# Kernel optimization log

Hardware: AMD Instinct MI355X
Metric: run time of the kernel (lower is better)

Reference implementation:

```python
import math
import jax, jax.numpy as jnp
from jax import lax

D_MODEL = 2048
BATCH = 4
SEQ = 2048
DEPTH = 2
DEC_BATCH = 128
DEC_SEQ = 4

N_EVEN = (DEPTH + 1) // 2
N_ODD = DEPTH // 2
PLE_DIM = 256
D_FF = 4 * D_MODEL
CONV_W = 4
CHUNK = 64
LN_EPS = 1e-5
RMS_EPS = 1e-6
DN_ALPHA = (2 * DEPTH) ** 0.25
DN_BETA = (8 * DEPTH) ** -0.25

A_HEADS = D_MODEL // 256
A_DK = 128
A_DV = 128
A_QK = A_HEADS * A_DK
A_V = A_HEADS * A_DV
LRU_W = D_MODEL // 2
B_BLOCKS = 8
B_BW = LRU_W // B_BLOCKS
LRU_C = 8.0
CONV_CH = 2 * A_QK + A_V + LRU_W
PROJ_E = CONV_CH + A_V + LRU_W + 2 * A_HEADS
MIX_E = A_V + LRU_W
C_HEADS = D_MODEL // 256
C_DK = 128
C_DV = 256
C_QK = C_HEADS * C_DK
C_V = C_HEADS * C_DV
PROJ_O = 2 * C_QK + 2 * C_V + 2 * C_HEADS


F32 = jnp.float32


def layer_norm(x, g, b):
    xf = x.astype(F32)
    mu = jnp.mean(xf, -1, keepdims=True)
    var = jnp.mean(jnp.square(xf - mu), -1, keepdims=True)
    return ((xf - mu) * lax.rsqrt(var + LN_EPS) * g.astype(F32) + b.astype(F32)).astype(x.dtype)


def rms_norm(x, w):
    xf = x.astype(F32)
    return xf * lax.rsqrt(jnp.mean(xf * xf, -1, keepdims=True) + RMS_EPS) * w.astype(F32)


def l2_normalize(x):
    xf = x.astype(F32)
    return xf * lax.rsqrt(jnp.sum(xf * xf, -1, keepdims=True) + 1e-6)


def causal_conv(u, buf, w, b):
    T = u.shape[1]
    full = jnp.concatenate([buf.astype(u.dtype), u], axis=1)
    out = sum(full[:, j:j + T] * w[j] for j in range(CONV_W)) + b
    return out, full[:, T:]


def to_chunks(x, L):
    B, T, H = x.shape[:3]
    x = x.reshape((B, T // L, L, H) + x.shape[3:])
    return jnp.moveaxis(x, (1, 3), (0, 2))


def from_chunks(x):
    x = jnp.moveaxis(x, (0, 2), (1, 3))
    B, NC, L, H = x.shape[:4]
    return x.reshape((B, NC * L, H) + x.shape[4:])


def gated_delta_rule(q, k, v, g, beta, s0, L):
    qc, kc, vc = (to_chunks(t.astype(F32), L) for t in (q, k, v))
    gc = jnp.cumsum(to_chunks(g.astype(F32), L), axis=-1)
    bc = to_chunks(beta.astype(F32), L)
    idx = jnp.arange(L)
    tril = idx[:, None] >= idx[None, :]
    decay = jnp.exp(jnp.where(tril, gc[..., :, None] - gc[..., None, :], -jnp.inf))
    kb = kc * bc[..., None]
    m_strict = jnp.where(idx[:, None] > idx[None, :],
                         jnp.einsum('nbhid,nbhjd->nbhij', kb, kc) * decay, 0.0)
    eye = jnp.eye(L, dtype=F32)
    t_inv = lax.linalg.triangular_solve(eye + m_strict, jnp.broadcast_to(eye, m_strict.shape),
                                        left_side=True, lower=True)
    u = jnp.einsum('nbhij,nbhjd->nbhid', t_inv, vc * bc[..., None])
    w = jnp.einsum('nbhij,nbhjd->nbhid', t_inv, kb * jnp.exp(gc)[..., None])
    qk = jnp.einsum('nbhid,nbhjd->nbhij', qc, kc) * decay

    def step(s, xs):
        q_i, k_i, u_i, w_i, qk_i, g_i = xs
        v_new = u_i - jnp.einsum('bhik,bhkv->bhiv', w_i, s)
        o = (jnp.einsum('bhik,bhkv->bhiv', q_i * jnp.exp(g_i)[..., None], s)
             + jnp.einsum('bhij,bhjv->bhiv', qk_i, v_new))
        g_last = g_i[..., -1:]
        s = (s * jnp.exp(g_last)[..., None]
             + jnp.einsum('bhik,bhiv->bhkv', k_i * jnp.exp(g_last - g_i)[..., None], v_new))
        return s, o

    s_fin, o = lax.scan(step, s0.astype(F32), (qc, kc, u, w, qk, gc))
    return from_chunks(o), s_fin


def rg_lru(x, r_pre, i_pre, lam, h0):
    log_a = -LRU_C * jax.nn.sigmoid(r_pre.astype(F32)) * jax.nn.softplus(-lam.astype(F32))
    a = jnp.exp(log_a)
    bx = jnp.sqrt(-jnp.expm1(2.0 * log_a)) * jax.nn.sigmoid(i_pre.astype(F32)) * x.astype(F32)
    bx = bx.at[:, 0].add(a[:, 0] * h0.astype(F32))

    def combine(left, right):
        a1, b1 = left
        a2, b2 = right
        return a1 * a2, a2 * b1 + b2

    _, h = lax.associative_scan(combine, (a, bx), axis=1)
    return h, h[:, -1]


def mlstm_chunked(q, k, v, ig, fg, c0, n0, m0, L):
    qc, kc, vc = (to_chunks(t.astype(F32), L) for t in (q, k, v))
    igc = to_chunks(ig.astype(F32), L)
    bcum = jnp.cumsum(jax.nn.log_sigmoid(to_chunks(fg.astype(F32), L)), axis=-1)
    idx = jnp.arange(L)
    tril = idx[:, None] >= idx[None, :]
    d_intra = jnp.where(tril, bcum[..., :, None] - bcum[..., None, :] + igc[..., None, :], -jnp.inf)
    g_end = bcum[..., -1:] - bcum + igc
    qk = jnp.einsum('nbhtk,nbhsk->nbhts', qc, kc)

    def step(carry, xs):
        c, n, m = carry
        q_i, k_i, v_i, b_i, d_i, ge_i, qk_i = xs
        inter = b_i + m[..., None]
        m_t = jnp.maximum(inter, jnp.max(d_i, -1))
        e = jnp.exp(inter - m_t)
        s = qk_i * jnp.exp(d_i - m_t[..., None])
        num = (e[..., None] * jnp.einsum('bhtk,bhvk->bhtv', q_i, c)
               + jnp.einsum('bhts,bhsv->bhtv', s, v_i))
        den = e * jnp.einsum('bhtk,bhk->bht', q_i, n) + jnp.sum(s, -1)
        h = num / jnp.maximum(jnp.abs(den), jnp.exp(-m_t))[..., None]
        b_last = b_i[..., -1]
        m_new = jnp.maximum(b_last + m, jnp.max(ge_i, -1))
        sc = jnp.exp(b_last + m - m_new)
        w_s = jnp.exp(ge_i - m_new[..., None])
        c = sc[..., None, None] * c + jnp.einsum('bhs,bhsv,bhsk->bhvk', w_s, v_i, k_i)
        n = sc[..., None] * n + jnp.einsum('bhs,bhsk->bhk', w_s, k_i)
        return (c, n, m_new), h

    (c, n, m), h = lax.scan(step, (c0.astype(F32), n0.astype(F32), m0.astype(F32)),
                            (qc, kc, vc, bcum, d_intra, g_end, qk))
    return from_chunks(h), c, n, m


def delta_lru_mixer(x, conv_buf, s_delta, h_lru, w_in, w_conv, b_conv, a_log, dt_bias, norm_w,
                    w_r, b_r, w_i, b_i, lam, w_out, L):
    B, T, _ = x.shape
    proj = x @ w_in
    s1 = CONV_CH
    s2 = s1 + A_V
    s3 = s2 + LRU_W
    s4 = s3 + A_HEADS
    conv_in, z, gate, a_pre, b_pre = jnp.split(proj, [s1, s2, s3, s4], axis=-1)
    conv_out, conv_new = causal_conv(conv_in, conv_buf, w_conv, b_conv)
    q, k, v, xr = jnp.split(conv_out, [A_QK, 2 * A_QK, 2 * A_QK + A_V], axis=-1)
    q = l2_normalize(jax.nn.silu(q).reshape(B, T, A_HEADS, A_DK)) * (A_DK ** -0.5)
    k = l2_normalize(jax.nn.silu(k).reshape(B, T, A_HEADS, A_DK))
    v = jax.nn.silu(v).reshape(B, T, A_HEADS, A_DV)
    g = -jnp.exp(a_log.astype(F32)) * jax.nn.softplus(a_pre.astype(F32) + dt_bias.astype(F32))
    beta = jax.nn.sigmoid(b_pre.astype(F32))
    o, s_new = gated_delta_rule(q, k, v, g, beta, s_delta, L)
    y_a = (rms_norm(o, norm_w) * jax.nn.silu(z.reshape(B, T, A_HEADS, A_DV).astype(F32))).reshape(B, T, A_V)
    xb = xr.reshape(B, T, B_BLOCKS, B_BW)
    r_pre = jnp.einsum('btnc,ncd->btnd', xb, w_r).reshape(B, T, LRU_W) + b_r
    i_pre = jnp.einsum('btnc,ncd->btnd', xb, w_i).reshape(B, T, LRU_W) + b_i
    h, h_last = rg_lru(xr, r_pre, i_pre, lam, h_lru)
    y_b = h * jax.nn.gelu(gate.astype(F32))
    y = jnp.concatenate([y_a, y_b], axis=-1).astype(x.dtype) @ w_out
    return y, conv_new, s_new, h_last


def mlstm_mixer(x, c0, n0, m0, w_in, b_ig, b_fg, norm_w, w_out, L):
    B, T, _ = x.shape
    proj = x @ w_in
    cuts = [C_QK, 2 * C_QK, 2 * C_QK + C_V, 2 * C_QK + 2 * C_V, 2 * C_QK + 2 * C_V + C_HEADS]
    q, k, v, o_pre, ig, fg = jnp.split(proj, cuts, axis=-1)
    q = q.reshape(B, T, C_HEADS, C_DK)
    k = k.reshape(B, T, C_HEADS, C_DK) * (C_DK ** -0.5)
    v = v.reshape(B, T, C_HEADS, C_DV)
    ig = ig.astype(F32) + b_ig.astype(F32)
    fg = fg.astype(F32) + b_fg.astype(F32)
    h, c, n, m = mlstm_chunked(q, k, v, ig, fg, c0, n0, m0, L)
    y = rms_norm(h, norm_w.reshape(C_HEADS, C_DV)) * jax.nn.sigmoid(o_pre.reshape(B, T, C_HEADS, C_DV).astype(F32))
    y = y.reshape(B, T, C_V).astype(x.dtype) @ w_out
    return y, c, n, m


def run_trunk(x, p, conv, delta, lru, mc, mn, mm, W):
    T = x.shape[1]
    L = math.gcd(T, CHUNK)
    conv_o, delta_o, lru_o, mc_o, mn_o, mm_o = [], [], [], [], [], []
    for layer in range(DEPTH):
        j = layer // 2
        if layer % 2 == 0:
            mix, cb, sd, hl = delta_lru_mixer(
                x, conv[j], delta[j], lru[j], W['w_in_e'][j], W['w_conv_e'][j], W['b_conv_e'][j],
                W['a_log_e'][j], W['dt_bias_e'][j], W['delta_norm_e'][j], W['lru_wr_e'][j],
                W['lru_br_e'][j], W['lru_wi_e'][j], W['lru_bi_e'][j], W['lru_lambda_e'][j],
                W['w_out_e'][j], L)
            conv_o.append(cb)
            delta_o.append(sd)
            lru_o.append(hl)
        else:
            mix, c, n, m = mlstm_mixer(
                x, mc[j], mn[j], mm[j], W['w_in_o'][j], W['b_ig_o'][j], W['b_fg_o'][j],
                W['mlstm_norm_o'][j], W['w_out_o'][j], L)
            mc_o.append(c)
            mn_o.append(n)
            mm_o.append(m)
        h = layer_norm(DN_ALPHA * x + mix.astype(x.dtype), W['ln1_g'][layer], W['ln1_b'][layer])
        ff = jnp.square(jax.nn.relu(h @ W['w_up'][layer])) @ W['w_down'][layer]
        h = layer_norm(DN_ALPHA * h + ff, W['ln2_g'][layer], W['ln2_b'][layer])
        gate = jax.nn.sigmoid((h @ W['w_ple_gate'][layer]).astype(F32))
        x = (h.astype(F32) + gate * (p[layer] @ W['w_ple'][layer]).astype(F32)).astype(x.dtype)
    return (x, jnp.stack(conv_o), jnp.stack(delta_o), jnp.stack(lru_o),
            jnp.stack(mc_o), jnp.stack(mn_o), jnp.stack(mm_o))


def setup_inputs(seed: int = 0) -> dict:
    key = jax.random.key(seed)
    ks = iter(jax.random.split(key, 48))

# ... rest of the reference not shown
```

## Files before the change

kernel.hip:

```cpp
#include <hip/hip_runtime.h>
#include <hip/hip_cooperative_groups.h>
#include <cstdio>
#include <cstdint>
namespace cg = cooperative_groups;

#ifndef PROBE_MASK
#define PROBE_MASK 0
#endif
#define PROBE_P (-1)
#define PROBE_SUB 0
#ifndef MK_N_LAUNCHES
#define MK_N_LAUNCHES 1
#endif

namespace pg8 {
#define PG8_LAS __attribute__((address_space(3)))
typedef unsigned short bf16_t;
typedef short bf16x8 __attribute__((ext_vector_type(8)));
typedef float f32x4 __attribute__((ext_vector_type(4)));
typedef unsigned u32x4 __attribute__((ext_vector_type(4)));
constexpr int BM = 256, BK = 64, HALF = 128, HTB = HALF * BK * 2, STAGE_BYTES = 8 * HTB, NXCD = 8, WGM = 8;

__host__ __device__ __forceinline__ int lds_byte(int r, int c) { const int st = (r >> 4) * 2 + (c >> 5), rr = r & 15, cc = c & 31, ob = rr * 64 + cc * 2; return st * 1024 + (ob ^ (((ob >> 9) & 1) << 5)); }
__host__ __device__ __forceinline__ void stage_rc(int b, int& R, int& C) { const int st = b / 1024, sb = b % 1024, swz = sb ^ (((sb >> 9) & 1) << 5); R = (st >> 1) * 16 + swz / 64; C = (st & 1) * 32 + (swz % 64) / 2; }
// ... 369 lines not shown
            __builtin_amdgcn_fence(__ATOMIC_RELEASE, "agent");
            asm volatile("s_waitcnt vmcnt(0)" ::: "memory");
            const unsigned og = xb_add(&bar[XB_TOP], 1u);
            const unsigned tg = og / nx;
            if (og + 1u == (tg + 1u) * nx) xb_add(&bar[XB_TOPGEN], 1u);
            else XB_SPIN(xb_ld(&bar[XB_TOPGEN]) == tg, bar);
            __builtin_amdgcn_fence(__ATOMIC_ACQUIRE, "agent");
            xb_add(&bar[XB_XGEN(b.x)], 1u);
            asm volatile("s_waitcnt vmcnt(0)" ::: "memory");
        } else {
            XB_SPIN(xb_ld(&bar[XB_XGEN(b.x)]) == gen, bar);
            __builtin_amdgcn_fence(__ATOMIC_ACQUIRE, "agent");
            asm volatile("s_waitcnt vmcnt(0)" ::: "memory");
        }
    }
    __syncthreads();
}

struct Args { const float* in[35]; float* out; unsigned char* ws; int ph_lo, ph_hi; };
typedef const __attribute__((address_space(4))) Args* ArgsP;
enum { I_XP = 0, I_XS, I_PP, I_PS, I_SCONV, I_SDELTA, I_SLRU, I_SMC, I_SMN, I_SMM, I_WINE, I_WCONV, I_BCONV, I_ALOG, I_DTB, I_DNORM, I_LWR, I_LBR, I_LWI, I_LBI, I_LLAM, I_WOUTE,
       I_WINO, I_BIG, I_BFG, I_MNORM, I_WOUTO, I_LN1G, I_LN1B, I_LN2G, I_LN2B, I_WUP, I_WDOWN, I_WPLE, I_WGATE };

__device__ __forceinline__ void p0_transpose_item(const float* W, int K, int N, int Npad, bf16* WT, LAS float* scr, int item, int lane) {
    const int nblk = Npad / 32, kb = item / nblk, nb = item % nblk, k0 = 64 * kb, n0 = 32 * nb;
    const int r = lane >> 3, c4 = lane & 7;
    const bool ok = (n0 + 4 * c4) < N;
    f32x4 v[8];
#pragma unroll
    for (int i = 0; i < 8; ++i) v[i] = ok ? __builtin_nontemporal_load((const f32x4*)(W + (size_t)(k0 + 8 * i + r) * N + n0 + 4 * c4)) : (f32x4){0.f, 0.f, 0.f, 0.f};
#pragma unroll
    for (int i = 0; i < 8; ++i) { LAS float* d = scr + (8 * i + r) * 33 + 4 * c4; d[0] = v[i].x; d[1] = v[i].y; d[2] = v[i].z; d[3] = v[i].w; }
    LDS_WAIT(); asm volatile("" ::: "memory");
    const int c = lane & 7;
#pragma unroll
    for (int j = 0; j < 4; ++j) { const int n = (lane >> 3) + 8 * j; const LAS float* s = scr + (8 * c) * 33 + n;
        v4u o; o.x = pk2(s[0 * 33], s[1 * 33]); o.y = pk2(s[2 * 33], s[3 * 33]); o.z = pk2(s[4 * 33], s[5 * 33]); o.w = pk2(s[6 * 33], s[7 * 33]);
        *(v4u*)(WT + (size_t)(n0 + n) * K + k0 + 8 * c) = o; }
    LDS_WAIT(); asm volatile("" ::: "memory");
}
__device__ __forceinline__ void row_to_bf16(const float* src, bf16* dst, int n, int lane) {
    for (int j = 0; j < n / 256; ++j) { const f32x4 v = *(const f32x4*)(src + j * 256 + lane * 4); v2u o; o.x = pk2(v.x, v.y); o.y = pk2(v.z, v.w); *(v2u*)(dst + j * 256 + lane * 4) = o; }
}

namespace cv { constexpr int I_IN = (D / 64) * (NPROJ_PAD / 32), I_SQ = (D / 64) * (D / 32), I_UP = (D / 64) * (FF / 32), I_DN = (FF / 64) * (D / 32), I_PL = (PLE / 64) * (D / 32);
               constexpr int N_FIRST = I_IN + 128, N_REST = I_IN + 2 * I_SQ + 2 * I_UP + 2 * I_DN + 2 * I_PL + 2 * I_SQ; }
__device__ __forceinline__ void convert_first_item(ArgsP a, LAS float* scr, int r, int lane) {
    unsigned char* ws = a->ws;
    if (r < cv::I_IN) { p0_transpose_item(a->in[I_WINE], D, NPROJ, NPROJ_PAD, (bf16*)(ws + WS_WINE), scr, r, lane); return; } r -= cv::I_IN;
    { const int mat = r / 64, blk = (r / 8) & 7; p0_transpose_item(a->in[mat == 0 ? I_LWR : I_LWI] + (size_t)blk * 16384, 128, 128, 128, (bf16*)(ws + WS_LRUW) + (size_t)(mat * 8 + blk) * 16384, scr, r % 8, lane); }
}
__device__ __forceinline__ void convert_rest_item(ArgsP a, LAS float* scr, int r, int lane) {
    using namespace cv; unsigned char* ws = a->ws;
    if (r < I_SQ) { p0_transpose_item(a->in[I_WOUTE], D, D, D, (bf16*)(ws + WS_WOUTE), scr, r, lane); return; } r -= I_SQ;
    if (r < I_UP) { p0_transpose_item(a->in[I_WUP], D, FF, FF, (bf16*)(ws + WS_WUP), scr, r, lane); return; } r -= I_UP;
    if (r < I_DN) { p0_transpose_item(a->in[I_WDOWN], FF, D, D, (bf16*)(ws + WS_WDOWN), scr, r, lane); return; } r -= I_DN;
    if (r < I_PL) { p0_transpose_item(a->in[I_WPLE], PLE, D, D, (bf16*)(ws + WS_WPLE), scr, r, lane); return; } r -= I_PL;
    if (r < I_SQ) { p0_transpose_item(a->in[I_WGATE], D, D, D, (bf16*)(ws + WS_WGATE), scr, r, lane); return; } r -= I_SQ;
    if (r < I_IN) { p0_transpose_item(a->in[I_WINO], D, NPROJ, NPROJ_PAD, (bf16*)(ws + WS_WINO), scr, r, lane); return; } r -= I_IN;
    if (r < I_SQ) { p0_transpose_item(a->in[I_WOUTO], D, D, D, (bf16*)(ws + WS_WOUTO), scr, r, lane); return; } r -= I_SQ;
    if (r < I_UP) { p0_transpose_item(a->in[I_WUP] + (size_t)D * FF, D, FF, FF, (bf16*)(ws + WS_WUP) + (size_t)D * FF, scr, r, lane); return; } r -= I_UP;
    if (r < I_DN) { p0_transpose_item(a->in[I_WDOWN] + (size_t)D * FF, FF, D, D, (bf16*)(ws + WS_WDOWN) + (size_t)D * FF, scr, r, lane); return; } r -= I_DN;
    if (r < I_PL) { p0_transpose_item(a->in[I_WPLE] + (size_t)PLE * D, PLE, D, D, (bf16*)(ws + WS_WPLE) + (size_t)PLE * D, scr, r, lane); return; } r -= I_PL;
    p0_transpose_item(a->in[I_WGATE] + (size_t)D * D, D, D, D, (bf16*)(ws + WS_WGATE) + (size_t)D * D, scr, r, lane);
}
__device__ __forceinline__ void phase_convert(ArgsP a, LAS unsigned char* lds, int gw, int NGW, int wave, int lane) {
    unsigned char* ws = a->ws;
    LAS float* scr = (LAS float*)(lds + wave * 16384);
    for (int it = gw; it < cv::N_FIRST; it += NGW) convert_first_item(a, scr, it, lane);
    bf16* xb = (bf16*)(ws + WS_XB);
    for (int m = gw; m < M; m += NGW) {
        const float* src = m < MP ? a->in[I_XP] + (size_t)m * D : a->in[I_XS] + (size_t)(m - MP) * D;
        row_to_bf16(src, xb + (size_t)m * D, D, lane);
    }
    bf16* pb = (bf16*)(ws + WS_PB);
    for (int r = gw; r < 2 * M; r += NGW) {
        const int l = r / M, m = r % M;
        const float* src = m < MP ? a->in[I_PP] + ((size_t)l * MP + m) * PLE : a->in[I_PS] + ((size_t)l * MS + (m - MP)) * PLE;
        row_to_bf16(src, pb + (size_t)r * PLE, PLE, lane);
    }
}

__device__ __forceinline__ float conv_in(const bf16* proj, int row0, int tq, int ch, const float* cstate) {
    if (tq >= 0) return bf2f(proj[(size_t)(row0 + tq) * NPROJ_PAD + ch]);
    return cstate ? cstate[(3 + tq) * 4096 + ch] : 0.f;
}
__device__ __forceinline__ float conv4(const bf16* proj, int row0, int t, int ch, const float* cstate, const float* wconv, const float* bconv) {
// ... 512 lines not shown
#pragma unroll
    for (int o = 1; o < 64; o <<= 1) { const float u = __shfl_up(v, o); if (lane >= o) v += u; }
    return v;
}
__device__ __forceinline__ float wave_incl_max(float v, int lane) {
#pragma unroll
    for (int o = 1; o < 64; o <<= 1) { const float u = __shfl_up(v, o); if (lane >= o) v = fmaxf(v, u); }
    return v;
}
__device__ __forceinline__ float wave_max(float v) {
#pragma unroll
    for (int o = 1; o < 64; o <<= 1) v = fmaxf(v, __shfl_xor(v, o));
    return v;
}
__device__ __forceinline__ void mlstm_scan_item(ArgsP a, LAS unsigned char* lds, int chain, int vs, const int tid) {
    const int lane = tid & 63, w = __builtin_amdgcn_readfirstlane(tid >> 6), fr = lane & 15, fq = lane >> 4;
    const int b = chain >> 3, h = chain & 7, row0 = b * TP;
    unsigned char* ws = a->ws;
    const bf16* proj = (const bf16*)(ws + WS_PROJ); const float* gates = (const float*)(ws + WS_GATES);
    LAS bf16* KT = (LAS bf16*)lds;
    LAS bf16* VT = (LAS bf16*)(lds + 36864);
    LAS float* wls = (LAS float*)(lds + 46080);
    const float big = a->in[I_BIG][h], bfg = a->in[I_BFG][h];
    const int ks0 = tid >> 4, kk8 = tid & 15;
    const int vtok = tid >> 2, vv8 = tid & 3;
    const bf16* kptr = proj + (size_t)(row0 + ks0) * NPROJ_PAD + 1024 + h * 128 + 8 * kk8;
    const bf16* vptr = proj + (size_t)(row0 + vtok) * NPROJ_PAD + 2048 + h * 256 + 32 * vs + 8 * vv8;
    const float* gptr = gates + (size_t)(row0 + lane) * 16 + h;
    f32x4 acc[2]; acc[0] = (f32x4){0.f, 0.f, 0.f, 0.f}; acc[1] = acc[0];
    float nst = 0.f, m = 0.f;
    v4u kq[2][2], vq[2]; float gi[2], gf[2];
#define ML_LOAD(set, c_) do { const size_t ro = (size_t)(c_) * 64 * NPROJ_PAD; kq[set][0] = *(const v4u*)(kptr + ro); kq[set][1] = *(const v4u*)(kptr + ro + (size_t)32 * NPROJ_PAD); \
        if (tid < 256) vq[set] = *(const v4u*)(vptr + ro); gi[set] = gptr[(size_t)(c_) * 64 * 16]; gf[set] = gptr[(size_t)(c_) * 64 * 16 + 8]; } while (0)
#define ML_STEP(set, c_) do { const int item = chain * 32 + (c_); \
        const float ig = gi[set] + big, lf = logsigf(gf[set] + bfg); \
        const float bcum = wave_incl_sum(lf, lane), blast = __shfl(bcum, 63), gend = blast - bcum + ig; \
        const float mnew = fmaxf(blast + m, wave_max(gend)), sc = expf(blast + m - mnew), wv = expf(gend - mnew) * 0.08838834764831845f; \
        LAS bf16* kt = KT + (set) * 9216; LAS bf16* vt = VT + (set) * 2304; \
        _Pragma("unroll") for (int i = 0; i < 2; ++i) { const unsigned uu[4] = {kq[set][i].x, kq[set][i].y, kq[set][i].z, kq[set][i].w}; const int tok = ks0 + 32 * i; \
            _Pragma("unroll") for (int e = 0; e < 4; ++e) { kt[(8 * kk8 + 2 * e) * 72 + tok] = (bf16)(uu[e] & 0xffffu); kt[(8 * kk8 + 2 * e + 1) * 72 + tok] = (bf16)(uu[e] >> 16); } } \
        if (tid < 256) { const float wt = __shfl(wv, 16 * w + (lane >> 2)); const unsigned uu[4] = {vq[set].x, vq[set].y, vq[set].z, vq[set].w}; \
            _Pragma("unroll") for (int e = 0; e < 4; ++e) { vt[(8 * vv8 + 2 * e) * 72 + vtok] = (bf16)f2bf(bflo(uu[e]) * wt); vt[(8 * vv8 + 2 * e + 1) * 72 + vtok] = (bf16)f2bf(bfhi(uu[e]) * wt); } } \
        if (w == 0) wls[(set) * 64 + lane] = wv; \
        if ((c_) + 2 < 32) ML_LOAD(set, (c_) + 2); \
        if (vs == 0 && tid == 0) ((float*)(ws + WS_MM))[item] = m; \
        __syncthreads(); \
        _Pragma("unroll") for (int vb = 0; vb < 2; ++vb) { *(v2u*)((bf16*)(ws + WS_MC) + ((size_t)item * 256 + 32 * vs + 16 * vb + fr) * 128 + 16 * w + 4 * fq) = pack4(acc[vb]); } \
        if (vs == 0 && tid < 128) { ((float*)(ws + WS_MN))[(size_t)item * 128 + tid] = nst; float sn = 0.f; \
            _Pragma("unroll") for (int s8 = 0; s8 < 8; ++s8) { const v4u kk = *(const LAS v4u*)(kt + tid * 72 + 8 * s8); const LAS float* wl = wls + (set) * 64 + 8 * s8; \
                sn += bflo(kk.x) * wl[0] + bfhi(kk.x) * wl[1] + bflo(kk.y) * wl[2] + bfhi(kk.y) * wl[3] + bflo(kk.z) * wl[4] + bfhi(kk.z) * wl[5] + bflo(kk.w) * wl[6] + bfhi(kk.w) * wl[7]; } \
            nst = sc * nst + sn; } \
        _Pragma("unroll") for (int vb = 0; vb < 2; ++vb) { acc[vb] = acc[vb] * sc; \
            _Pragma("unroll") for (int kt2 = 0; kt2 < 2; ++kt2) { const bf16x8 af = *(const LAS bf16x8*)(kt + (16 * w + fr) * 72 + 32 * kt2 + 8 * fq), bfv = *(const LAS bf16x8*)(vt + (16 * vb + fr) * 72 + 32 * kt2 + 8 * fq); \
                acc[vb] = MFMA32(af, bfv, acc[vb]); } } \
        m = mnew; } while (0)
    ML_LOAD(0, 0); ML_LOAD(1, 1);
#pragma unroll 1
    for (int c2 = 0; c2 < 32; c2 += 2) { ML_STEP(0, c2); ML_STEP(1, c2 + 1); }
#undef ML_LOAD
#undef ML_STEP
#pragma unroll
    for (int vb = 0; vb < 2; ++vb) *(f32x4*)(a->out + O_MCP + ((size_t)chain * 256 + 32 * vs + 16 * vb + fr) * 128 + 16 * w + 4 * fq) = acc[vb];
    if (vs == 0) { if (tid < 128) a->out[O_MNP + (size_t)chain * 128 + tid] = nst; if (tid == 0) a->out[O_MMP + chain] = m; }
    __syncthreads();
}

__device__ __forceinline__ void mlstm_out_item(ArgsP a, LAS unsigned char* lds, int item, const int tid) {
    const int c = item & 31, h = (item >> 5) & 7, b = item >> 8, row0 = b * TP + 64 * c;
    const int lane = tid & 63, w = __builtin_amdgcn_readfirstlane(tid >> 6), fr = lane & 15, fq = lane >> 4;
    unsigned char* ws = a->ws;
    const bf16* proj = (const bf16*)(ws + WS_PROJ); const float* gates = (const float*)(ws + WS_GATES);
    LAS bf16* VT = (LAS bf16*)lds;
    LAS float* ssq = (LAS float*)(lds + 36864);
    const float mc = ((const float*)(ws + WS_MM))[item];
    float av, Mt, et, em;
    { const float ig = gates[(size_t)(row0 + lane) * 16 + h] + a->in[I_BIG][h], lf = logsigf(gates[(size_t)(row0 + lane) * 16 + 8 + h] + a->in[I_BFG][h]);
      const float bcum = wave_incl_sum(lf, lane); av = ig - bcum; Mt = fmaxf(mc, wave_incl_max(av, lane)); et = expf(mc - Mt); em = expf(-(bcum + Mt)); }
#pragma unroll
    for (int i = 0; i < 4; ++i) { const int idx = tid + 512 * i, s = idx >> 5, v8 = idx & 31; const v4u u = *(const v4u*)(proj + (size_t)(row0 + s) * NPROJ_PAD + 2048 + h * 256 + 8 * v8);
        const unsigned uu[4] = {u.x, u.y, u.z, u.w};
#pragma unroll
        for (int e = 0; e < 4; ++e) { VT[(8 * v8 + 2 * e) * 72 + s] = (bf16)(uu[e] & 0xffffu); VT[(8 * v8 + 2 * e + 1) * 72 + s] = (bf16)(uu[e] >> 16); } }
    const int tb = w & 3, half = w >> 2, t = 16 * tb + fr;
    bf16x8 qf[4]; float qn = 0.f;
#pragma unroll
    for (int ks = 0; ks < 4; ++ks) { const v4u u = *(const v4u*)(proj + (size_t)(row0 + t) * NPROJ_PAD + h * 128 + 32 * ks + 8 * fq); qf[ks] = __builtin_bit_cast(bf16x8, u);
        const float* np = (const float*)(ws + WS_MN) + (size_t)item * 128 + 32 * ks + 8 * fq; const f32x4 n0 = *(const f32x4*)np, n1 = *(const f32x4*)(np + 4);
        qn += bflo(u.x) * n0.x + bfhi(u.x) * n0.y + bflo(u.y) * n0.z + bfhi(u.y) * n0.w + bflo(u.z) * n1.x + bfhi(u.z) * n1.y + bflo(u.w) * n1.z + bfhi(u.w) * n1.w; }
    qn += __shfl_xor(qn, 16); qn += __shfl_xor(qn, 32);
    const float Mtt = __shfl(Mt, t), ett = __shfl(et, t), emt = __shfl(em, t);
    const bf16* cs = (const bf16*)(ws + WS_MC) + (size_t)item * 256 * 128;
    v4u kfr[4][4];
#pragma unroll
    for (int sb = 0; sb < 4; ++sb) if (sb <= tb) {
#pragma unroll
        for (int ks = 0; ks < 4; ++ks) kfr[sb][ks] = *(const v4u*)(proj + (size_t)(row0 + 16 * sb + fr) * NPROJ_PAD + 1024 + h * 128 + 32 * ks + 8 * fq); }
    v2u smp[4]; float rowsum = 0.f;
#pragma unroll
    for (int sb = 0; sb < 4; ++sb) { smp[sb] = (v2u){0u, 0u};
        if (sb <= tb) { f32x4 qk = (f32x4){0.f, 0.f, 0.f, 0.f};
#pragma unroll
            for (int ks = 0; ks < 4; ++ks) qk = MFMA32(__builtin_bit_cast(bf16x8, kfr[sb][ks]), qf[ks], qk);
            f32x4 sm;
#pragma unroll
            for (int j = 0; j < 4; ++j) { const int s = 16 * sb + 4 * fq + j; const float as = __shfl(av, s); sm[j] = (s <= t) ? qk[j] * 0.08838834764831845f * expf(as - Mtt) : 0.f; rowsum += sm[j]; }
// ... 25 lines not shown
#pragma unroll
      for (int g4 = 0; g4 < 4; ++g4) { const int vb = 4 * grp + g4, vrow = 128 * half + 16 * vb + fr; f32x4 acc = accs[g4];
        { const v2u a0 = *(const LAS v2u*)(VT + vrow * 72 + 4 * fq), a1 = *(const LAS v2u*)(VT + vrow * 72 + 16 + 4 * fq); const v4u au = (v4u){a0.x, a0.y, a1.x, a1.y}; acc = MFMA32(__builtin_bit_cast(bf16x8, au), sf0, acc); }
        { const v2u a0 = *(const LAS v2u*)(VT + vrow * 72 + 32 + 4 * fq), a1 = *(const LAS v2u*)(VT + vrow * 72 + 48 + 4 * fq); const v4u au = (v4u){a0.x, a0.y, a1.x, a1.y}; acc = MFMA32(__builtin_bit_cast(bf16x8, au), sf1, acc); }
        hv[vb] = acc * hden; ss += (hv[vb].x * hv[vb].x + hv[vb].y * hv[vb].y) + (hv[vb].z * hv[vb].z + hv[vb].w * hv[vb].w); }
    }
    ss += __shfl_xor(ss, 16); ss += __shfl_xor(ss, 32);
    if (fq == 0) ssq[half * 64 + t] = ss;
    __syncthreads();
    const float rstd = rsqrtf((ssq[t] + ssq[64 + t]) * (1.f / 256.f) + RMS_EPS);
    const bf16* op = proj + (size_t)(row0 + t) * NPROJ_PAD + 4096 + h * 256 + 128 * half + 4 * fq;
    bf16* mp = (bf16*)(ws + WS_MIX) + (size_t)(row0 + t) * D + h * 256 + 128 * half + 4 * fq;
    const float* nw = a->in[I_MNORM] + h * 256 + 128 * half + 4 * fq;
    v2u opr[8];
#pragma unroll
    for (int vb = 0; vb < 8; ++vb) opr[vb] = *(const v2u*)(op + 16 * vb);
#pragma unroll
    for (int vb = 0; vb < 8; ++vb) { const v2u o = opr[vb]; const f32x4 n4 = *(const f32x4*)(nw + 16 * vb);
        f32x4 y; y.x = hv[vb].x * rstd * n4.x * sigm(bflo(o.x)); y.y = hv[vb].y * rstd * n4.y * sigm(bfhi(o.x)); y.z = hv[vb].z * rstd * n4.z * sigm(bflo(o.y)); y.w = hv[vb].w * rstd * n4.w * sigm(bfhi(o.y));
        *(v2u*)(mp + 16 * vb) = pack4(y); }
    __syncthreads();
}

__device__ __forceinline__ void phase_mixer_even(ArgsP a, LAS unsigned char* lds, int vcu, int G, const int tid) {
#pragma unroll 1
    for (int r = 0; r < 1 + (PROBE_SUB & 1); ++r)
#pragma unroll 1
    for (int it = vcu; it < 1024; it += G) delta_prep_item(a, lds, it, tid);
#pragma unroll 1
    for (int r = 0; r < 1 + ((PROBE_SUB >> 1) & 1); ++r)
#pragma unroll 1
    for (int it = vcu; it < 1024; it += G) lru_prep_item(a, lds, it, tid);
#pragma unroll 1
    for (int r = 0; r < 1 + ((PROBE_SUB >> 2) & 1); ++r)
#pragma unroll 1
    for (int j = vcu; j < 1024; j += G) { const int b = j >> 3, hn = j & 7; delta_rec_item(a, lds, MP + b * TS, TS, hn, a->in[I_SCONV] + (size_t)b * 3 * 4096, a->in[I_SDELTA] + (size_t)j * 16384, a->out + O_DELTAS + (size_t)j * 16384, tid); }
#pragma unroll 1
    for (int r = 0; r < 1 + ((PROBE_SUB >> 3) & 1); ++r)
#pragma unroll 1
    for (int j = vcu; j < 1024; j += G) { const int b = j >> 3, hn = j & 7; lru_rec_item(a, lds, MP + b * TS, TS, hn, a->in[I_SCONV] + (size_t)b * 3 * 4096, a->in[I_SLRU] + (size_t)b * 1024, a->out + O_LRUS + (size_t)b * 1024, tid); }
    const bf16* proj = (const bf16*)(a->ws + WS_PROJ);
    const int nconv = (BP + BS) * 3 * 4096;
    for (int i = vcu * NTHR + tid; i < nconv; i += G * NTHR) {
        const int ch = i & 4095, rj = i >> 12, j = rj % 3, b = rj / 3;
        if (b < BP) a->out[O_CONVP + (size_t)(b * 3 + j) * 4096 + ch] = bf2f(proj[(size_t)(b * TP + TP - 3 + j) * NPROJ_PAD + ch]);
        else { const int bs = b - BP; a->out[O_CONVS + (size_t)(bs * 3 + j) * 4096 + ch] = bf2f(proj[(size_t)(MP + bs * TS + 1 + j) * NPROJ_PAD + ch]); }
    }
}
__device__ __forceinline__ void phase_mixer_even_b(ArgsP a, LAS unsigned char* lds, int vcu, int G, const int tid) {
    const int w = __builtin_amdgcn_readfirstlane(tid >> 6);
    if (w == 0) { for (int it = vcu; it < 256; it += G) delta_scan_wave(a, it >> 3, it & 7, tid & 63); }
    else { LAS float* scr = (LAS float*)(lds + w * 16384);
#pragma unroll 1
        for (int it = vcu * 7 + (w - 1); it < cv::N_REST; it += G * 7) convert_rest_item(a, scr, it, tid & 63); }
}
__device__ __forceinline__ void phase_mixer_even_c(ArgsP a, LAS unsigned char* lds, int vcu, int G, const int tid) {
    const int w = tid >> 6;
#pragma unroll 1
    for (int it = vcu; it < 512; it += G) delta_out_wave(a, 2 * it + (w >> 2), w & 3, tid & 63);
#pragma unroll 1
    for (int it = vcu; it < 1024; it += G) lru_out_item(a, lds, it, tid);
    for (int chain = vcu; chain < 32; chain += G) {
        const float* src = (const float*)(a->ws + WS_DF) + (size_t)chain * 16384; float* dst = a->out + O_DELTAP + (size_t)chain * 16384;
        for (int e = tid; e < 16384; e += NTHR) { const int dk = e >> 7, dv = e & 127;
            dst[e] = src[((((dv >> 4) * 8 + (dk >> 4)) * 64 + ((dk >> 2) & 3) * 16 + (dv & 15)) << 2) + (dk & 3)]; }
    }
}
__device__ __forceinline__ void phase_mixer_odd(ArgsP a, LAS unsigned char* lds, int vcu, int G, const int tid) {
#pragma unroll 1
    for (int r = 0; r < 1 + ((PROBE_SUB >> 4) & 1); ++r)
#pragma unroll 1
    for (int it = vcu; it < 256; it += G) mlstm_scan_item(a, lds, it >> 3, it & 7, tid);
#pragma unroll 1
    for (int r = 0; r < 1 + ((PROBE_SUB >> 5) & 1); ++r)
#pragma unroll 1
    for (int j = vcu; j < 1024; j += G) { const int b = j >> 3, h = j & 7;
        mlstm_rec_item(a, lds, MP + b * TS, TS, h, a->in[I_SMC] + (size_t)j * 32768, a->in[I_SMN] + (size_t)j * 128, a->in[I_SMM] + j, a->out + O_MCS + (size_t)j * 32768, a->out + O_MNS + (size_t)j * 128, a->out + O_MMS + j, tid); }
}
__device__ __forceinline__ void phase_mixer_odd_b(ArgsP a, LAS unsigned char* lds, int vcu, int G, const int tid) {
#pragma unroll 1
    for (int it = vcu; it < 1024; it += G) mlstm_out_item(a, lds, it, tid);
}

__device__ __forceinline__ void phase_ln(const bf16* VB, const float* ST, const float* p1, const bf16* resid, const float* g, const float* bta, bf16* dst, LAS unsigned char* lds, int vcu, int G, const int tid) {
    const int lane = tid & 63, w = __builtin_amdgcn_readfirstlane(tid >> 6), gw = vcu * NWAVES + w, NGW = G * NWAVES;
    {
        LAS float* red = (LAS float*)lds;
        for (int r0 = 2 * vcu; r0 < MS; r0 += 2 * G) {
            const int r = r0 + (w >> 2), q = w & 3, col = 512 * q + 8 * lane; const size_t off = (size_t)(MP + r) * D + col;
            const float* q1 = p1 + (size_t)r * D + col;
            f32x4 x0 = *(const f32x4*)q1, x1 = *(const f32x4*)(q1 + 4);
#pragma unroll
            for (int ch = 1; ch < 16; ++ch) { x0 = x0 + *(const f32x4*)(q1 + (size_t)ch * 512 * D); x1 = x1 + *(const f32x4*)(q1 + (size_t)ch * 512 * D + 4); }
            const v4u rr = *(const v4u*)(resid + off);
            float v[8] = {x0.x + DN_ALPHA * bflo(rr.x), x0.y + DN_ALPHA * bfhi(rr.x), x0.z + DN_ALPHA * bflo(rr.y), x0.w + DN_ALPHA * bfhi(rr.y),
                          x1.x + DN_ALPHA * bflo(rr.z), x1.y + DN_ALPHA * bfhi(rr.z), x1.z + DN_ALPHA * bflo(rr.w), x1.w + DN_ALPHA * bfhi(rr.w)};
            float s = 0.f, ss = 0.f;
#pragma unroll
            for (int i = 0; i < 8; ++i) { s += v[i]; ss += v[i] * v[i]; }
            s = wave_sum(s); ss = wave_sum(ss);
// ... 151 lines not shown
```

Baseline: 2.869 ms.

## Software-pipeline weight conversion and mLSTM sample recurrence with register double-buffering

Splits the weight transpose into separate load and finish steps and double-buffers it across loop iterations, so the global loads for the next item are in flight while the current one goes through LDS. Replaces the generic mLSTM sample recurrence with a specialised 4-token kernel. Its C-state loads are prefetched into registers one item ahead, and it uses MFMA for the q·C readout. Also remaps the K/V staging loads in the mLSTM scan and output paths to use a lane-per-token layout. The cost is much higher register pressure from the duplicated prefetch buffers, which may reduce occupancy.

```diff
diff --git a/kernel.hip b/kernel.hip
--- a/kernel.hip
+++ b/kernel.hip
@@ -415,22 +415,28 @@
 enum { I_XP = 0, I_XS, I_PP, I_PS, I_SCONV, I_SDELTA, I_SLRU, I_SMC, I_SMN, I_SMM, I_WINE, I_WCONV, I_BCONV, I_ALOG, I_DTB, I_DNORM, I_LWR, I_LBR, I_LWI, I_LBI, I_LLAM, I_WOUTE,
        I_WINO, I_BIG, I_BFG, I_MNORM, I_WOUTO, I_LN1G, I_LN1B, I_LN2G, I_LN2B, I_WUP, I_WDOWN, I_WPLE, I_WGATE };
 
-__device__ __forceinline__ void p0_transpose_item(const float* W, int K, int N, int Npad, bf16* WT, LAS float* scr, int item, int lane) {
-    const int nblk = Npad / 32, kb = item / nblk, nb = item % nblk, k0 = 64 * kb, n0 = 32 * nb;
+struct TDesc { const float* W; bf16* WT; int K, N, Npad, item; };
+__device__ __forceinline__ void t_load(const TDesc& d, int lane, f32x4 (&v)[8]) {
+    const int nblk = d.Npad / 32, kb = d.item / nblk, nb = d.item % nblk, k0 = 64 * kb, n0 = 32 * nb;
+    const int r = lane >> 3, c4 = lane & 7; const bool ok = (n0 + 4 * c4) < d.N;
+#pragma unroll
+    for (int i = 0; i < 8; ++i) v[i] = ok ? __builtin_nontemporal_load((const f32x4*)(d.W + (size_t)(k0 + 8 * i + r) * d.N + n0 + 4 * c4)) : (f32x4){0.f, 0.f, 0.f, 0.f};
+}
+__device__ __forceinline__ void t_finish(const TDesc& d, LAS float* scr, int lane, const f32x4 (&v)[8]) {
+    const int nblk = d.Npad / 32, kb = d.item / nblk, nb = d.item % nblk, k0 = 64 * kb, n0 = 32 * nb;
     const int r = lane >> 3, c4 = lane & 7;
-    const bool ok = (n0 + 4 * c4) < N;
-    f32x4 v[8];
-#pragma unroll
-    for (int i = 0; i < 8; ++i) v[i] = ok ? __builtin_nontemporal_load((const f32x4*)(W + (size_t)(k0 + 8 * i + r) * N + n0 + 4 * c4)) : (f32x4){0.f, 0.f, 0.f, 0.f};
-#pragma unroll
-    for (int i = 0; i < 8; ++i) { LAS float* d = scr + (8 * i + r) * 33 + 4 * c4; d[0] = v[i].x; d[1] = v[i].y; d[2] = v[i].z; d[3] = v[i].w; }
+#pragma unroll
+    for (int i = 0; i < 8; ++i) { LAS float* q = scr + (8 * i + r) * 33 + 4 * c4; q[0] = v[i].x; q[1] = v[i].y; q[2] = v[i].z; q[3] = v[i].w; }
     LDS_WAIT(); asm volatile("" ::: "memory");
     const int c = lane & 7;
 #pragma unroll
     for (int j = 0; j < 4; ++j) { const int n = (lane >> 3) + 8 * j; const LAS float* s = scr + (8 * c) * 33 + n;
         v4u o; o.x = pk2(s[0 * 33], s[1 * 33]); o.y = pk2(s[2 * 33], s[3 * 33]); o.z = pk2(s[4 * 33], s[5 * 33]); o.w = pk2(s[6 * 33], s[7 * 33]);
-        *(v4u*)(WT + (size_t)(n0 + n) * K + k0 + 8 * c) = o; }
+        *(v4u*)(d.WT + (size_t)(n0 + n) * d.K + k0 + 8 * c) = o; }
     LDS_WAIT(); asm volatile("" ::: "memory");
+}
+__device__ __forceinline__ void p0_transpose_item(const float* W, int K, int N, int Npad, bf16* WT, LAS float* scr, int item, int lane) {
+    const TDesc d{W, WT, K, N, Npad, item}; f32x4 v[8]; t_load(d, lane, v); t_finish(d, scr, lane, v);
 }
 __device__ __forceinline__ void row_to_bf16(const float* src, bf16* dst, int n, int lane) {
     for (int j = 0; j < n / 256; ++j) { const f32x4 v = *(const f32x4*)(src + j * 256 + lane * 4); v2u o; o.x = pk2(v.x, v.y); o.y = pk2(v.z, v.w); *(v2u*)(dst + j * 256 + lane * 4) = o; }
@@ -443,19 +449,19 @@
     if (r < cv::I_IN) { p0_transpose_item(a->in[I_WINE], D, NPROJ, NPROJ_PAD, (bf16*)(ws + WS_WINE), scr, r, lane); return; } r -= cv::I_IN;
     { const int mat = r / 64, blk = (r / 8) & 7; p0_transpose_item(a->in[mat == 0 ? I_LWR : I_LWI] + (size_t)blk * 16384, 128, 128, 128, (bf16*)(ws + WS_LRUW) + (size_t)(mat * 8 + blk) * 16384, scr, r % 8, lane); }
 }
-__device__ __forceinline__ void convert_rest_item(ArgsP a, LAS float* scr, int r, int lane) {
+__device__ __forceinline__ TDesc decode_rest(ArgsP a, int r) {
     using namespace cv; unsigned char* ws = a->ws;
-    if (r < I_SQ) { p0_transpose_item(a->in[I_WOUTE], D, D, D, (bf16*)(ws + WS_WOUTE), scr, r, lane); return; } r -= I_SQ;
-    if (r < I_UP) { p0_transpose_item(a->in[I_WUP], D, FF, FF, (bf16*)(ws + WS_WUP), scr, r, lane); return; } r -= I_UP;
-    if (r < I_DN) { p0_transpose_item(a->in[I_WDOWN], FF, D, D, (bf16*)(ws + WS_WDOWN), scr, r, lane); return; } r -= I_DN;
-    if (r < I_PL) { p0_transpose_item(a->in[I_WPLE], PLE, D, D, (bf16*)(ws + WS_WPLE), scr, r, lane); return; } r -= I_PL;
-    if (r < I_SQ) { p0_transpose_item(a->in[I_WGATE], D, D, D, (bf16*)(ws + WS_WGATE), scr, r, lane); return; } r -= I_SQ;
-    if (r < I_IN) { p0_transpose_item(a->in[I_WINO], D, NPROJ, NPROJ_PAD, (bf16*)(ws + WS_WINO), scr, r, lane); return; } r -= I_IN;
-    if (r < I_SQ) { p0_transpose_item(a->in[I_WOUTO], D, D, D, (bf16*)(ws + WS_WOUTO), scr, r, lane); return; } r -= I_SQ;
-    if (r < I_UP) { p0_transpose_item(a->in[I_WUP] + (size_t)D * FF, D, FF, FF, (bf16*)(ws + WS_WUP) + (size_t)D * FF, scr, r, lane); return; } r -= I_UP;
-    if (r < I_DN) { p0_transpose_item(a->in[I_WDOWN] + (size_t)D * FF, FF, D, D, (bf16*)(ws + WS_WDOWN) + (size_t)D * FF, scr, r, lane); return; } r -= I_DN;
-    if (r < I_PL) { p0_transpose_item(a->in[I_WPLE] + (size_t)PLE * D, PLE, D, D, (bf16*)(ws + WS_WPLE) + (size_t)PLE * D, scr, r, lane); return; } r -= I_PL;
-    p0_transpose_item(a->in[I_WGATE] + (size_t)D * D, D, D, D, (bf16*)(ws + WS_WGATE) + (size_t)D * D, scr, r, lane);
+    if (r < I_SQ) return TDesc{a->in[I_WOUTE], (bf16*)(ws + WS_WOUTE), D, D, D, r}; r -= I_SQ;
+    if (r < I_UP) return TDesc{a->in[I_WUP], (bf16*)(ws + WS_WUP), D, FF, FF, r}; r -= I_UP;
+    if (r < I_DN) return TDesc{a->in[I_WDOWN], (bf16*)(ws + WS_WDOWN), FF, D, D, r}; r -= I_DN;
+    if (r < I_PL) return TDesc{a->in[I_WPLE], (bf16*)(ws + WS_WPLE), PLE, D, D, r}; r -= I_PL;
+    if (r < I_SQ) return TDesc{a->in[I_WGATE], (bf16*)(ws + WS_WGATE), D, D, D, r}; r -= I_SQ;
+    if (r < I_IN) return TDesc{a->in[I_WINO], (bf16*)(ws + WS_WINO), D, NPROJ, NPROJ_PAD, r}; r -= I_IN;
+    if (r < I_SQ) return TDesc{a->in[I_WOUTO], (bf16*)(ws + WS_WOUTO), D, D, D, r}; r -= I_SQ;
+    if (r < I_UP) return TDesc{a->in[I_WUP] + (size_t)D * FF, (bf16*)(ws + WS_WUP) + (size_t)D * FF, D, FF, FF, r}; r -= I_UP;
+    if (r < I_DN) return TDesc{a->in[I_WDOWN] + (size_t)D * FF, (bf16*)(ws + WS_WDOWN) + (size_t)D * FF, FF, D, D, r}; r -= I_DN;
+    if (r < I_PL) return TDesc{a->in[I_WPLE] + (size_t)PLE * D, (bf16*)(ws + WS_WPLE) + (size_t)PLE * D, PLE, D, D, r}; r -= I_PL;
+    return TDesc{a->in[I_WGATE] + (size_t)D * D, (bf16*)(ws + WS_WGATE) + (size_t)D * D, D, D, D, r};
 }
 __device__ __forceinline__ void phase_convert(ArgsP a, LAS unsigned char* lds, int gw, int NGW, int wave, int lane) {
     unsigned char* ws = a->ws;
@@ -1014,25 +1020,23 @@
     LAS bf16* VT = (LAS bf16*)(lds + 36864);
     LAS float* wls = (LAS float*)(lds + 46080);
     const float big = a->in[I_BIG][h], bfg = a->in[I_BFG][h];
-    const int ks0 = tid >> 4, kk8 = tid & 15;
-    const int vtok = tid >> 2, vv8 = tid & 3;
-    const bf16* kptr = proj + (size_t)(row0 + ks0) * NPROJ_PAD + 1024 + h * 128 + 8 * kk8;
-    const bf16* vptr = proj + (size_t)(row0 + vtok) * NPROJ_PAD + 2048 + h * 256 + 32 * vs + 8 * vv8;
+    const bf16* kptr = proj + (size_t)(row0 + lane) * NPROJ_PAD + 1024 + h * 128 + 16 * w;
+    const bf16* vptr = proj + (size_t)(row0 + lane) * NPROJ_PAD + 2048 + h * 256 + 32 * vs + 8 * (w & 3);
     const float* gptr = gates + (size_t)(row0 + lane) * 16 + h;
     f32x4 acc[2]; acc[0] = (f32x4){0.f, 0.f, 0.f, 0.f}; acc[1] = acc[0];
     float nst = 0.f, m = 0.f;
     v4u kq[2][2], vq[2]; float gi[2], gf[2];
-#define ML_LOAD(set, c_) do { const size_t ro = (size_t)(c_) * 64 * NPROJ_PAD; kq[set][0] = *(const v4u*)(kptr + ro); kq[set][1] = *(const v4u*)(kptr + ro + (size_t)32 * NPROJ_PAD); \
-        if (tid < 256) vq[set] = *(const v4u*)(vptr + ro); gi[set] = gptr[(size_t)(c_) * 64 * 16]; gf[set] = gptr[(size_t)(c_) * 64 * 16 + 8]; } while (0)
+#define ML_LOAD(set, c_) do { const size_t ro = (size_t)(c_) * 64 * NPROJ_PAD; kq[set][0] = *(const v4u*)(kptr + ro); kq[set][1] = *(const v4u*)(kptr + ro + 8); \
+        if (w < 4) vq[set] = *(const v4u*)(vptr + ro); gi[set] = gptr[(size_t)(c_) * 64 * 16]; gf[set] = gptr[(size_t)(c_) * 64 * 16 + 8]; } while (0)
 #define ML_STEP(set, c_) do { const int item = chain * 32 + (c_); \
         const float ig = gi[set] + big, lf = logsigf(gf[set] + bfg); \
         const float bcum = wave_incl_sum(lf, lane), blast = __shfl(bcum, 63), gend = blast - bcum + ig; \
         const float mnew = fmaxf(blast + m, wave_max(gend)), sc = expf(blast + m - mnew), wv = expf(gend - mnew) * 0.08838834764831845f; \
         LAS bf16* kt = KT + (set) * 9216; LAS bf16* vt = VT + (set) * 2304; \
-        _Pragma("unroll") for (int i = 0; i < 2; ++i) { const unsigned uu[4] = {kq[set][i].x, kq[set][i].y, kq[set][i].z, kq[set][i].w}; const int tok = ks0 + 32 * i; \
-            _Pragma("unroll") for (int e = 0; e < 4; ++e) { kt[(8 * kk8 + 2 * e) * 72 + tok] = (bf16)(uu[e] & 0xffffu); kt[(8 * kk8 + 2 * e + 1) * 72 + tok] = (bf16)(uu[e] >> 16); } } \
-        if (tid < 256) { const float wt = __shfl(wv, 16 * w + (lane >> 2)); const unsigned uu[4] = {vq[set].x, vq[set].y, vq[set].z, vq[set].w}; \
-            _Pragma("unroll") for (int e = 0; e < 4; ++e) { vt[(8 * vv8 + 2 * e) * 72 + vtok] = (bf16)f2bf(bflo(uu[e]) * wt); vt[(8 * vv8 + 2 * e + 1) * 72 + vtok] = (bf16)f2bf(bfhi(uu[e]) * wt); } } \
+        _Pragma("unroll") for (int i = 0; i < 2; ++i) { const unsigned uu[4] = {kq[set][i].x, kq[set][i].y, kq[set][i].z, kq[set][i].w}; const int kr = 8 * (2 * w + i); \
+            _Pragma("unroll") for (int e = 0; e < 4; ++e) { kt[(kr + 2 * e) * 72 + lane] = (bf16)(uu[e] & 0xffffu); kt[(kr + 2 * e + 1) * 72 + lane] = (bf16)(uu[e] >> 16); } } \
+        if (w < 4) { const unsigned uu[4] = {vq[set].x, vq[set].y, vq[set].z, vq[set].w}; \
+            _Pragma("unroll") for (int e = 0; e < 4; ++e) { vt[(8 * w + 2 * e) * 72 + lane] = (bf16)f2bf(bflo(uu[e]) * wv); vt[(8 * w + 2 * e + 1) * 72 + lane] = (bf16)f2bf(bfhi(uu[e]) * wv); } } \
         if (w == 0) wls[(set) * 64 + lane] = wv; \
         if ((c_) + 2 < 32) ML_LOAD(set, (c_) + 2); \
         if (vs == 0 && tid == 0) ((float*)(ws + WS_MM))[item] = m; \
@@ -1068,11 +1072,14 @@
     float av, Mt, et, em;
     { const float ig = gates[(size_t)(row0 + lane) * 16 + h] + a->in[I_BIG][h], lf = logsigf(gates[(size_t)(row0 + lane) * 16 + 8 + h] + a->in[I_BFG][h]);
       const float bcum = wave_incl_sum(lf, lane); av = ig - bcum; Mt = fmaxf(mc, wave_incl_max(av, lane)); et = expf(mc - Mt); em = expf(-(bcum + Mt)); }
-#pragma unroll
-    for (int i = 0; i < 4; ++i) { const int idx = tid + 512 * i, s = idx >> 5, v8 = idx & 31; const v4u u = *(const v4u*)(proj + (size_t)(row0 + s) * NPROJ_PAD + 2048 + h * 256 + 8 * v8);
-        const unsigned uu[4] = {u.x, u.y, u.z, u.w};
-#pragma unroll
-        for (int e = 0; e < 4; ++e) { VT[(8 * v8 + 2 * e) * 72 + s] = (bf16)(uu[e] & 0xffffu); VT[(8 * v8 + 2 * e + 1) * 72 + s] = (bf16)(uu[e] >> 16); } }
+    {
+        v4u vu[4];
+#pragma unroll
+        for (int i = 0; i < 4; ++i) vu[i] = *(const v4u*)(proj + (size_t)(row0 + lane) * NPROJ_PAD + 2048 + h * 256 + 8 * (w + 8 * i));
+#pragma unroll
+        for (int i = 0; i < 4; ++i) { const unsigned uu[4] = {vu[i].x, vu[i].y, vu[i].z, vu[i].w}; const int vr = 8 * (w + 8 * i);
+#pragma unroll
+            for (int e = 0; e < 4; ++e) { VT[(vr + 2 * e) * 72 + lane] = (bf16)(uu[e] & 0xffffu); VT[(vr + 2 * e + 1) * 72 + lane] = (bf16)(uu[e] >> 16); } } }
     const int tb = w & 3, half = w >> 2, t = 16 * tb + fr;
     bf16x8 qf[4]; float qn = 0.f;
 #pragma unroll
@@ -1144,6 +1151,95 @@
     __syncthreads();
 }
 
+
+__device__ __forceinline__ void mlstm_sample_load(ArgsP a, int j, const int tid, f32x4 (&cst)[2][4][2]) {
+    const int lane = tid & 63, w = __builtin_amdgcn_readfirstlane(tid >> 6), fr = lane & 15, fq = lane >> 4;
+    const float* C0 = a->in[I_SMC] + (size_t)j * 32768;
+#pragma unroll
+    for (int vb = 0; vb < 2; ++vb)
+#pragma unroll
+        for (int ksp = 0; ksp < 4; ++ksp) { const float* cp = C0 + (size_t)(32 * w + 16 * vb + fr) * 128 + 32 * ksp + 4 * fq; cst[vb][ksp][0] = __builtin_nontemporal_load((const f32x4*)cp); cst[vb][ksp][1] = __builtin_nontemporal_load((const f32x4*)(cp + 16)); }
+}
+__device__ __forceinline__ void mlstm_sample_item(ArgsP a, LAS unsigned char* lds, int j, const int tid, const f32x4 (&cst)[2][4][2]) {
+    const int b = j >> 3, h = j & 7, row0 = MP + b * TS;
+    const int lane = tid & 63, w = __builtin_amdgcn_readfirstlane(tid >> 6), fr = lane & 15, fq = lane >> 4;
+    unsigned char* ws = a->ws;
+    const bf16* proj = (const bf16*)(ws + WS_PROJ); const float* gates = (const float*)(ws + WS_GATES);
+    float* Cout = a->out + O_MCS + (size_t)j * 32768;
+    LAS float* qs = (LAS float*)lds;
+    LAS float* ks = qs + 512;
+    LAS float* vs = ks + 512;
+    LAS float* gs = vs + 1024;
+    LAS float* qkr = gs + 8;
+    LAS float* qnl = qkr + 16;
+    LAS float* hbuf = qnl + 8;
+#pragma unroll
+    for (int tok = 0; tok < 4; ++tok) { const bf16* pr = proj + (size_t)(row0 + tok) * NPROJ_PAD;
+        if (tid < 128) qs[tok * 128 + tid] = bf2f(pr[h * 128 + tid]); else if (tid < 256) ks[tok * 128 + tid - 128] = bf2f(pr[1024 + h * 128 + (tid - 128)]) * 0.08838834764831845f; else vs[tok * 256 + tid - 256] = bf2f(pr[2048 + h * 256 + (tid - 256)]); }
+    if (tid < 4) { gs[tid * 2] = gates[(size_t)(row0 + tid) * 16 + h] + a->in[I_BIG][h]; gs[tid * 2 + 1] = gates[(size_t)(row0 + tid) * 16 + 8 + h] + a->in[I_BFG][h]; }
+    const float n0a = a->in[I_SMN][(size_t)j * 128 + lane], n0b = a->in[I_SMN][(size_t)j * 128 + 64 + lane];
+    const float m0 = a->in[I_SMM][j];
+    __syncthreads();
+#pragma unroll
+    for (int i = 0; i < 2; ++i) { const int p = 2 * w + i, t = p >> 2, sx = p & 3; const float d = wave_sum(qs[t * 128 + lane] * ks[sx * 128 + lane] + qs[t * 128 + 64 + lane] * ks[sx * 128 + 64 + lane]); if (lane == 0) qkr[p] = d; }
+    if (w < 4) { const float d = wave_sum(qs[w * 128 + lane] * n0a + qs[w * 128 + 64 + lane] * n0b); if (lane == 0) qnl[w] = d; }
+    float bc[4], ig[4], mt[4], m = m0, bsum = 0.f;
+#pragma unroll
+    for (int t = 0; t < 4; ++t) { ig[t] = gs[t * 2]; const float lf = logsigf(gs[t * 2 + 1]); bsum += lf; bc[t] = bsum; m = fmaxf(lf + m, ig[t]); mt[t] = m; }
+    const float scf = expf(bc[3] + m0 - mt[3]);
+    float wsf[4], et[4];
+#pragma unroll
+    for (int t = 0; t < 4; ++t) { wsf[t] = expf(bc[3] - bc[t] + ig[t] - mt[3]); et[t] = expf(bc[t] + m0 - mt[t]); }
+    __syncthreads();
+    float S[4][4], hden[4];
+#pragma unroll
+    for (int t = 0; t < 4; ++t) { float den = et[t] * qnl[t];
+#pragma unroll
+        for (int sx = 0; sx < 4; ++sx) { S[t][sx] = (sx <= t) ? qkr[t * 4 + sx] * expf(bc[t] - bc[sx] + ig[sx] - mt[t]) : 0.f; den += S[t][sx]; }
+        hden[t] = 1.f / fmaxf(fabsf(den), expf(-mt[t])); }
+    bf16x8 qa[4];
+#pragma unroll
+    for (int ksp = 0; ksp < 4; ++ksp) { v4u u = (v4u){0u, 0u, 0u, 0u};
+        if (fr < 4) { const f32x4 x0 = *(const LAS f32x4*)(qs + fr * 128 + 32 * ksp + 4 * fq), x1 = *(const LAS f32x4*)(qs + fr * 128 + 32 * ksp + 16 + 4 * fq); u.x = pk2(x0.x, x0.y); u.y = pk2(x0.z, x0.w); u.z = pk2(x1.x, x1.y); u.w = pk2(x1.z, x1.w); }
+        qa[ksp] = __builtin_bit_cast(bf16x8, u); }
+#pragma unroll
+    for (int vb = 0; vb < 2; ++vb) { const int v = 32 * w + 16 * vb + fr;
+        float vw[4];
+#pragma unroll
+        for (int sx = 0; sx < 4; ++sx) vw[sx] = vs[sx * 256 + v] * wsf[sx];
+        f32x4 dacc = (f32x4){0.f, 0.f, 0.f, 0.f};
+#pragma unroll
+        for (int ksp = 0; ksp < 4; ++ksp) { const f32x4 c0 = cst[vb][ksp][0], c1 = cst[vb][ksp][1];
+            v4u u; u.x = pk2(c0.x, c0.y); u.y = pk2(c0.z, c0.w); u.z = pk2(c1.x, c1.y); u.w = pk2(c1.z, c1.w);
+            dacc = MFMA32(qa[ksp], __builtin_bit_cast(bf16x8, u), dacc);
+            f32x4 n0v = c0 * scf, n1v = c1 * scf;
+#pragma unroll
+            for (int sx = 0; sx < 4; ++sx) { const f32x4 k0 = *(const LAS f32x4*)(ks + sx * 128 + 32 * ksp + 4 * fq), k1 = *(const LAS f32x4*)(ks + sx * 128 + 32 * ksp + 16 + 4 * fq); n0v = n0v + k0 * vw[sx]; n1v = n1v + k1 * vw[sx]; }
+            float* op = Cout + (size_t)v * 128 + 32 * ksp + 4 * fq; __builtin_nontemporal_store(n0v, (f32x4*)op); __builtin_nontemporal_store(n1v, (f32x4*)(op + 16)); }
+        if (fq == 0) {
+#pragma unroll
+            for (int t = 0; t < 4; ++t) { float num = et[t] * dacc[t];
+#pragma unroll
+                for (int sx = 0; sx < 4; ++sx) num += S[t][sx] * vs[sx * 256 + v];
+                hbuf[t * 256 + v] = num * hden[t]; } }
+    }
+    if (tid < 128) { float nn = scf * a->in[I_SMN][(size_t)j * 128 + tid];
+#pragma unroll
+        for (int sx = 0; sx < 4; ++sx) nn += wsf[sx] * ks[sx * 128 + tid];
+        a->out[O_MNS + (size_t)j * 128 + tid] = nn; }
+    if (tid == 0) a->out[O_MMS + j] = mt[3];
+    __syncthreads();
+    if (w < 4) { const int tok = w, row = row0 + tok; float hv[4]; float ss = 0.f;
+#pragma unroll
+        for (int i = 0; i < 4; ++i) { hv[i] = hbuf[tok * 256 + i * 64 + lane]; ss += hv[i] * hv[i]; }
+        const float rstd = rsqrtf(wave_sum(ss) * (1.f / 256.f) + RMS_EPS);
+        const float* nw = a->in[I_MNORM] + h * 256; bf16* mix = (bf16*)(ws + WS_MIX);
+#pragma unroll
+        for (int i = 0; i < 4; ++i) { const int vi = i * 64 + lane; const float op = bf2f(proj[(size_t)row * NPROJ_PAD + 4096 + h * 256 + vi]);
+            mix[(size_t)row * D + h * 256 + vi] = (bf16)f2bf(hv[i] * rstd * nw[vi] * sigm(op)); } }
+    __syncthreads();
+}
+
 __device__ __forceinline__ void phase_mixer_even(ArgsP a, LAS unsigned char* lds, int vcu, int G, const int tid) {
 #pragma unroll 1
     for (int r = 0; r < 1 + (PROBE_SUB & 1); ++r)
@@ -1173,8 +1269,20 @@
     const int w = __builtin_amdgcn_readfirstlane(tid >> 6);
     if (w == 0) { for (int it = vcu; it < 256; it += G) delta_scan_wave(a, it >> 3, it & 7, tid & 63); }
     else { LAS float* scr = (LAS float*)(lds + w * 16384);
-#pragma unroll 1
-        for (int it = vcu * 7 + (w - 1); it < cv::N_REST; it += G * 7) convert_rest_item(a, scr, it, tid & 63); }
+        const int lane = tid & 63, stride = G * 7; int it = vcu * 7 + (w - 1);
+        TDesc dA, dB; f32x4 vA[8], vB[8];
+        if (it < cv::N_REST) { dA = decode_rest(a, it); t_load(dA, lane, vA);
+#pragma unroll 1
+            for (;;) {
+                const int itB = it + stride; const bool hasB = itB < cv::N_REST;
+                if (hasB) { dB = decode_rest(a, itB); t_load(dB, lane, vB); }
+                t_finish(dA, scr, lane, vA);
+                if (!hasB) break;
+                it = itB + stride; const bool hasA = it < cv::N_REST;
+                if (hasA) { dA = decode_rest(a, it); t_load(dA, lane, vA); }
+                t_finish(dB, scr, lane, vB);
+                if (!hasA) break;
+            } } }
 }
 __device__ __forceinline__ void phase_mixer_even_c(ArgsP a, LAS unsigned char* lds, int vcu, int G, const int tid) {
     const int w = tid >> 6;
@@ -1195,9 +1303,21 @@
     for (int it = vcu; it < 256; it += G) mlstm_scan_item(a, lds, it >> 3, it & 7, tid);
 #pragma unroll 1
     for (int r = 0; r < 1 + ((PROBE_SUB >> 5) & 1); ++r)
-#pragma unroll 1
-    for (int j = vcu; j < 1024; j += G) { const int b = j >> 3, h = j & 7;
-        mlstm_rec_item(a, lds, MP + b * TS, TS, h, a->in[I_SMC] + (size_t)j * 32768, a->in[I_SMN] + (size_t)j * 128, a->in[I_SMM] + j, a->out + O_MCS + (size_t)j * 32768, a->out + O_MNS + (size_t)j * 128, a->out + O_MMS + j, tid); }
+    {
+        f32x4 cA[2][4][2], cB[2][4][2]; int j = vcu;
+        if (j < 1024) { mlstm_sample_load(a, j, tid, cA);
+#pragma unroll 1
+            for (;;) {
+                const int jB = j + G; const bool hasB = jB < 1024;
+                if (hasB) mlstm_sample_load(a, jB, tid, cB);
+                mlstm_sample_item(a, lds, j, tid, cA);
+                if (!hasB) break;
+                j = jB + G; const bool hasA = j < 1024;
+                if (hasA) mlstm_sample_load(a, j, tid, cA);
+                mlstm_sample_item(a, lds, jB, tid, cB);
+                if (!hasA) break;
+            } }
+    }
 }
 __device__ __forceinline__ void phase_mixer_odd_b(ArgsP a, LAS unsigned char* lds, int vcu, int G, const int tid) {
 #pragma unroll 1
```

New measurement: 2.728 ms. 1.05x faster.
